# Performance work log

Hardware: AMD Instinct MI355X
Metric: run time of the kernel (lower is better)

Reference implementation:

```python
import jax, jax.numpy as jnp
from jax import lax


D_MODEL = 1024
BATCH = 16
SEQ = 4096
DEPTH = 2
DEC_BATCH = 2
DEC_SEQ = 16384

GRID_W = 64
HEAD_DIM = 64
NA_HEADS = 8
RW_HEADS = 8
NA_WIDTH = NA_HEADS * HEAD_DIM
RW_WIDTH = RW_HEADS * HEAD_DIM
MIX_WIDTH = NA_WIDTH + RW_WIDTH
WIN_ROWS_MAX = 8
WIN_COLS = 16
DECAY_LORA = 64
AAA_LORA = 64
GATE_LORA = 128
N_DIR = 2
RW_COLS = 3 * RW_WIDTH + N_DIR * DECAY_LORA + N_DIR * AAA_LORA + GATE_LORA
PROJ_WIDTH = 3 * NA_WIDTH + RW_COLS
D_FF = 2816
PLE_DIM = 256
NORM_EPS = 1e-6
LNX_EPS = 64e-5
DECAY_SCALE = 0.606531


def rms_norm(x, g):
    xf = x.astype(jnp.float32)
    y = xf * lax.rsqrt(jnp.mean(xf * xf, axis=-1, keepdims=True) + NORM_EPS)
    return (y * g.astype(jnp.float32)).astype(x.dtype)


def swiglu(x, wg, wu, wd):
    return (jax.nn.silu(x @ wg) * (x @ wu)) @ wd


def centred_shift_delta(u):
    prev = jnp.pad(u[:, :-1], ((0, 0), (1, 0), (0, 0)))
    nxt = jnp.pad(u[:, 1:], ((0, 0), (0, 1), (0, 0)))
    return 0.5 * (prev + nxt) - u


def neighbourhood_attention(q, k, v, rpb):
    B, T, _ = q.shape
    rows = T // GRID_W
    wr = min(WIN_ROWS_MAX, rows)
    scale = HEAD_DIM ** -0.5

    def grid(z):
        return z.reshape(B, rows, GRID_W, NA_HEADS, HEAD_DIM)

    qg = grid(q * scale)
    kg = grid(k)
    vg = grid(v)
    col = jnp.arange(GRID_W)
    col_start = jnp.clip(col - WIN_COLS // 2, 0, GRID_W - WIN_COLS)
    col_idx = col_start[:, None] + jnp.arange(WIN_COLS)[None, :]
    col_bias_idx = col_idx - col[:, None] + (WIN_COLS - 1)

    def one_row(args):
        i, q_row = args
        row_start = jnp.clip(i - wr // 2, 0, rows - wr)
        k_rows = lax.dynamic_slice_in_dim(kg, row_start, wr, axis=1)
        v_rows = lax.dynamic_slice_in_dim(vg, row_start, wr, axis=1)
        k_win = k_rows[:, :, col_idx]
        v_win = v_rows[:, :, col_idx]
        row_bias_idx = row_start + jnp.arange(wr) - i + (WIN_ROWS_MAX - 1)
        bias = rpb[:, row_bias_idx[:, None, None], col_bias_idx[None, :, :]]
        s = jnp.einsum('bjhd,bajchd->bhjac', q_row, k_win).astype(jnp.float32)
        s = s + jnp.transpose(bias, (0, 2, 1, 3)).astype(jnp.float32)[None]
        p = jax.nn.softmax(s.reshape(B, NA_HEADS, GRID_W, wr * WIN_COLS), axis=-1)
        p = p.reshape(B, NA_HEADS, GRID_W, wr, WIN_COLS).astype(v.dtype)
        return jnp.einsum('bhjac,bajchd->bjhd', p, v_win)

    o = lax.map(one_row, (jnp.arange(rows), jnp.moveaxis(qg, 1, 0)))
    return jnp.moveaxis(o, 0, 1).reshape(B, T, NA_WIDTH)


def wkv7_scan(r, w, k, v, a, b, reverse):
    T, B, H, N = r.shape

    def step(S, inp):
        r_t, w_t, k_t, v_t, a_t, b_t = inp
        sa = jnp.einsum('bhvk,bhk->bhv', S, a_t)
        S = S * w_t[:, :, None, :] + sa[..., None] * b_t[:, :, None, :] + v_t[..., None] * k_t[:, :, None, :]
        y = jnp.einsum('bhvk,bhk->bhv', S, r_t)
        return S, y

    S0 = jnp.zeros((B, H, N, N), jnp.float32)
    _, y = lax.scan(step, S0, (r, w, k, v, a, b), reverse=reverse)
    return y


def rwkv7_bidirectional(u, mu, w0, w_up, a0, a_up, g_up, k_k, k_a, r_k, lnx_w, lnx_b):
    B, T, _ = u.shape
    out_dtype = u.dtype
    u = (u + mu * centred_shift_delta(u)).astype(jnp.float32)
    r = u[..., 0:RW_WIDTH]
    k = u[..., RW_WIDTH:2 * RW_WIDTH]
    v = u[..., 2 * RW_WIDTH:3 * RW_WIDTH]
    lo = 3 * RW_WIDTH
    w_low = [u[..., lo + d * DECAY_LORA:lo + (d + 1) * DECAY_LORA] for d in range(N_DIR)]
    lo = lo + N_DIR * DECAY_LORA
    a_low = [u[..., lo + d * AAA_LORA:lo + (d + 1) * AAA_LORA] for d in range(N_DIR)]
    lo = lo + N_DIR * AAA_LORA
    g_low = u[..., lo:lo + GATE_LORA]

    def heads(z):
        return z.reshape(B, T, RW_HEADS, HEAD_DIM)

    def tmajor(z):
        return jnp.swapaxes(z, 0, 1)

    g = jax.nn.sigmoid(g_low) @ g_up.astype(jnp.float32)
    kk = heads(k * k_k)
    kk = kk / jnp.maximum(jnp.sqrt(jnp.sum(kk * kk, axis=-1, keepdims=True)), 1e-12)
    rh = heads(r)
    vh = heads(v)
    wkv = None
    bonus = None
    for d in range(N_DIR):
        z = w0[d] + jnp.tanh(w_low[d]) @ w_up[d]
        w = jnp.exp(-DECAY_SCALE * jax.nn.sigmoid(z.astype(jnp.float32)))
        a = jax.nn.sigmoid((a0[d] + a_low[d] @ a_up[d]).astype(jnp.float32))
        kd = heads(k * (1.0 + (a - 1.0) * k_a))
        ah = heads(a)
        y = wkv7_scan(tmajor(rh), tmajor(heads(w)), tmajor(kd), tmajor(vh), tmajor(-kk), tmajor(kk * ah), reverse=(d == 1))
        y = tmajor(y)
        bd = jnp.sum(rh * kd * r_k, axis=-1, keepdims=True) * vh
        wkv = y if wkv is None else wkv + y
        bonus = bd if bonus is None else bonus + bd
    mean = jnp.mean(wkv, axis=-1, keepdims=True)
    var = jnp.mean(jnp.square(wkv - mean), axis=-1, keepdims=True)
    yn = ((wkv - mean) * lax.rsqrt(var + LNX_EPS)).reshape(B, T, RW_WIDTH) * lnx_w + lnx_b
    out = (yn + bonus.reshape(B, T, RW_WIDTH)) * g
    return out.astype(out_dtype)


def encoder_trunk(x, p, w):
    h = x
    for i in range(DEPTH):
        h = h + 0.5 * swiglu(rms_norm(h, w['ffn1_norm'][i]), w['ffn1_wg'][i], w['ffn1_wu'][i], w['ffn1_wd'][i])
        n = rms_norm(h, w['mix_norm'][i])
        proj = n @ w['w_in'][i]
        q = proj[..., 0:NA_WIDTH]
        k = proj[..., NA_WIDTH:2 * NA_WIDTH]
        v = proj[..., 2 * NA_WIDTH:3 * NA_WIDTH]
        y_na = neighbourhood_attention(q, k, v, w['na_rpb'][i])
        y_rw = rwkv7_bidirectional(proj[..., 3 * NA_WIDTH:], w['rw_mu'][i], w['rw_w0'][i], w['rw_w_up'][i],
                                   w['rw_a0'][i], w['rw_a_up'][i], w['rw_g_up'][i], w['rw_k_k'][i],
                                   w['rw_k_a'][i], w['rw_r_k'][i], w['rw_lnx_w'][i], w['rw_lnx_b'][i])
        h = h + jnp.concatenate([y_na, y_rw], axis=-1) @ w['w_out'][i]
        h = h + 0.5 * swiglu(rms_norm(h, w['ffn2_norm'][i]), w['ffn2_wg'][i], w['ffn2_wu'][i], w['ffn2_wd'][i])
        gate = jax.nn.sigmoid(rms_norm(h, w['ple_norm'][i]) @ w['ple_gate'][i])
        h = h + gate * (p[i] @ w['ple_up'][i])
    return rms_norm(h, w['final_norm'])


def setup_inputs(seed: int = 0) -> dict:
    key = jax.random.key(seed)
    ks = jax.random.split(key, 40)
    f32 = jnp.float32

    def nrm(k, shape, scale):
        return jax.random.normal(k, shape, f32) * scale

    L = DEPTH
    return {
        'x_prompt': nrm(ks[0], (BATCH, SEQ, D_MODEL), 1.0),
        'x_sample': nrm(ks[1], (DEC_BATCH, DEC_SEQ, D_MODEL), 1.0),
        'p_prompt': nrm(ks[2], (DEPTH, BATCH, SEQ, PLE_DIM), 1.0),
        'p_sample': nrm(ks[3], (DEPTH, DEC_BATCH, DEC_SEQ, PLE_DIM), 1.0),
        'ffn1_norm': 1.0 + nrm(ks[4], (L, D_MODEL), 0.05),
        'ffn1_wg': nrm(ks[5], (L, D_MODEL, D_FF), D_MODEL ** -0.5),
        'ffn1_wu': nrm(ks[6], (L, D_MODEL, D_FF), D_MODEL ** -0.5),
        'ffn1_wd': nrm(ks[7], (L, D_FF, D_MODEL), D_FF ** -0.5),
        'mix_norm': 1.0 + nrm(ks[8], (L, D_MODEL), 0.05),
        'w_in': nrm(ks[9], (L, D_MODEL, PROJ_WIDTH), D_MODEL ** -0.5),
        'na_rpb': nrm(ks[10], (L, NA_HEADS, 2 * WIN_ROWS_MAX - 1, 2 * WIN_COLS - 1), 0.5),
        'rw_mu': jax.random.uniform(ks[11], (L, RW_COLS), f32),
        'rw_w0': -1.0 + nrm(ks[12], (L, N_DIR, RW_WIDTH), 1.5),
        'rw_w_up': nrm(ks[13], (L, N_DIR, DECAY_LORA, RW_WIDTH), 0.5 * DECAY_LORA ** -0.5),
        'rw_a0': nrm(ks[14], (L, N_DIR, RW_WIDTH), 0.5),
        'rw_a_up': nrm(ks[15], (L, N_DIR, AAA_LORA, RW_WIDTH), 0.5 * AAA_LORA ** -0.5),
        'rw_g_up': nrm(ks[16], (L, GATE_LORA, RW_WIDTH), GATE_LORA ** -0.5),
        'rw_k_k': 0.85 + nrm(ks[17], (L, RW_WIDTH), 0.05),
        'rw_k_a': 1.0 + nrm(ks[18], (L, RW_WIDTH), 0.05),
        'rw_r_k': nrm(ks[19], (L, RW_HEADS, HEAD_DIM), 0.1),
        'rw_lnx_w': 1.0 + nrm(ks[20], (L, RW_WIDTH), 0.05),
        'rw_lnx_b': nrm(ks[21], (L, RW_WIDTH), 0.01),
        'w_out': nrm(ks[22], (L, MIX_WIDTH, D_MODEL), MIX_WIDTH ** -0.5),
        'ffn2_norm': 1.0 + nrm(ks[23], (L, D_MODEL), 0.05),
        'ffn2_wg': nrm(ks[24], (L, D_MODEL, D_FF), D_MODEL ** -0.5),
        'ffn2_wu': nrm(ks[25], (L, D_MODEL, D_FF), D_MODEL ** -0.5),
        'ffn2_wd': nrm(ks[26], (L, D_FF, D_MODEL), D_FF ** -0.5),
        'ple_norm': 1.0 + nrm(ks[27], (L, D_MODEL), 0.05),
        'ple_gate': nrm(ks[28], (L, D_MODEL, D_MODEL), D_MODEL ** -0.5),
        'ple_up': nrm(ks[29], (L, PLE_DIM, D_MODEL), PLE_DIM ** -0.5),
        'final_norm': 1.0 + nrm(ks[30], (D_MODEL,), 0.05),
    }


def reference(x_prompt, x_sample, p_prompt, p_sample, ffn1_norm, ffn1_wg, ffn1_wu, ffn1_wd, mix_norm, w_in,
              na_rpb, rw_mu, rw_w0, rw_w_up, rw_a0, rw_a_up, rw_g_up, rw_k_k, rw_k_a, rw_r_k, rw_lnx_w,
              rw_lnx_b, w_out, ffn2_norm, ffn2_wg, ffn2_wu, ffn2_wd, ple_norm, ple_gate, ple_up, final_norm):
    weights = dict(ffn1_norm=ffn1_norm, ffn1_wg=ffn1_wg, ffn1_wu=ffn1_wu, ffn1_wd=ffn1_wd, mix_norm=mix_norm,
                   w_in=w_in, na_rpb=na_rpb, rw_mu=rw_mu, rw_w0=rw_w0, rw_w_up=rw_w_up, rw_a0=rw_a0,
                   rw_a_up=rw_a_up, rw_g_up=rw_g_up, rw_k_k=rw_k_k, rw_k_a=rw_k_a, rw_r_k=rw_r_k,
                   rw_lnx_w=rw_lnx_w, rw_lnx_b=rw_lnx_b, w_out=w_out, ffn2_norm=ffn2_norm, ffn2_wg=ffn2_wg,
                   ffn2_wu=ffn2_wu, ffn2_wd=ffn2_wd, ple_norm=ple_norm, ple_gate=ple_gate, ple_up=ple_up,
                   final_norm=final_norm)
    y_prompt = encoder_trunk(x_prompt, p_prompt, weights)
    y_sample = encoder_trunk(x_sample, p_sample, weights)
    return (y_prompt, y_sample)
```

## Files before the change

kernel.hip:

```cpp
#include <hip/hip_runtime.h>
#include <hip/hip_cooperative_groups.h>
#include <cstdio>
#include <cstdint>
namespace cg = cooperative_groups;
#ifndef PHM
#define PHM 0xFFFF
#endif
#define PH(k) ((PHM >> (k)) & 1)

#define LAS __attribute__((address_space(3)))
typedef _Float16 h16;
typedef _Float16 h16x2 __attribute__((ext_vector_type(2)));
typedef _Float16 h16x4 __attribute__((ext_vector_type(4)));
typedef _Float16 h16x8 __attribute__((ext_vector_type(8)));
typedef _Float16 h16x8a __attribute__((ext_vector_type(8), may_alias));
typedef float f32x2 __attribute__((ext_vector_type(2)));
typedef float f32x4 __attribute__((ext_vector_type(4)));
typedef float f32x16 __attribute__((ext_vector_type(16)));
typedef unsigned u32x2 __attribute__((ext_vector_type(2)));
typedef unsigned u32x4 __attribute__((ext_vector_type(4)));
typedef unsigned u32x4a __attribute__((ext_vector_type(4), may_alias));

constexpr int D = 1024, FF = 2816, MP = 65536, MS = 32768, M = MP + MS, TP = 4096, TS = 16384, PLE = 256;
constexpr int NPROJ = 3584;
// ... 362 lines not shown
constexpr int NA_BTOFF = 2 * 512 * NA_PITCH;
__device__ __forceinline__ void na_item(const Args& a, int layer, int item, LAS unsigned char* lds, int tid, int lane, int wave) {
    int tok0, i, rows;
    if (item < 1024) { tok0 = (item >> 6) * TP; i = item & 63; rows = 64; } else { const int it2 = item - 1024; tok0 = MP + (it2 >> 8) * TS; i = it2 & 255; rows = 256; }
    int rs = i - 4; rs = rs < 0 ? 0 : (rs > rows - 8 ? rows - 8 : rs);
    unsigned char* ws = a.ws; const int g = item < 1024 ? 0 : 1;
    h16* MIX = GB_MIX(g); const h16* KNA = GB_KNA(g); const h16* VNA = GB_VNA(g);
    const float* rpb = a.in[I_RPB] + (size_t)layer * 8 * 15 * 31;
    const int wtok0 = tok0 + rs * 64;
    const int j = lane, aw = wave;
    const int tokq = tok0 + i * 64 + j;
    int cs = j - 8; cs = cs < 0 ? 0 : (cs > 48 ? 48 : cs);
    const int l31 = lane & 31, half = lane >> 5;
    LAS float* bt = (LAS float*)(lds + NA_BTOFF) + wave * 128;
    bt[lane] = 0.f; bt[64 + lane] = 0.f;
    u32x4 kreg[8], vreg[8];
    const size_t kvoff = (size_t)(wtok0 + (tid >> 3)) * 512 + (tid & 7) * 8;
#pragma unroll
    for (int it = 0; it < 8; ++it) { kreg[it] = *(const u32x4*)(KNA + kvoff + (size_t)it * (64 * 512)); vreg[it] = *(const u32x4*)(VNA + kvoff + (size_t)it * (64 * 512)); }
#pragma unroll 1
    for (int h = 0; h < 8; ++h) {
#pragma unroll
        for (int it = 0; it < 8; ++it) { const int key = (tid >> 3) + 64 * it, ch = tid & 7;
            *(LAS u32x4*)(lds + key * NA_PITCH + ch * 16) = kreg[it]; *(LAS u32x4*)(lds + NA_VOFF + key * NA_PITCH + ch * 16) = vreg[it]; }
        h16x8 qf[2][4];
#pragma unroll
        for (int nt = 0; nt < 2; ++nt)
#pragma unroll
            for (int ks = 0; ks < 4; ++ks) qf[nt][ks] = *(const h16x8*)(MIX + (size_t)(tok0 + i * 64 + l31 + 32 * nt) * 1024 + h * 64 + 16 * ks + 8 * half);
        if (lane < 31) bt[48 + lane] = rpb[((size_t)h * 15 + (rs + aw - i + 7)) * 31 + lane];
        __syncthreads();
        if (h + 1 < 8) {
#pragma unroll
            for (int it = 0; it < 8; ++it) { kreg[it] = *(const u32x4*)(KNA + kvoff + (size_t)it * (64 * 512) + (h + 1) * 64); vreg[it] = *(const u32x4*)(VNA + kvoff + (size_t)it * (64 * 512) + (h + 1) * 64); }
        }
        f32x16 acc[2][2];
#pragma unroll
        for (int mt = 0; mt < 2; ++mt)
#pragma unroll
            for (int nt = 0; nt < 2; ++nt)
#pragma unroll
                for (int r = 0; r < 16; ++r) acc[mt][nt][r] = 0.f;
#pragma unroll
        for (int mt = 0; mt < 2; ++mt)
#pragma unroll
            for (int ks = 0; ks < 4; ++ks) {
                const h16x8 kf = *(const LAS h16x8*)(lds + (aw * 64 + 32 * mt + l31) * NA_PITCH + (16 * ks + 8 * half) * 2);
                acc[mt][0] = __builtin_amdgcn_mfma_f32_32x32x16_f16(kf, qf[0][ks], acc[mt][0], 0, 0, 0);
                acc[mt][1] = __builtin_amdgcn_mfma_f32_32x32x16_f16(kf, qf[1][ks], acc[mt][1], 0, 0, 0);
            }
        float mxq[2], lq[2];
#pragma unroll
        for (int nt = 0; nt < 2; ++nt) {
            const int qc = l31 + 32 * nt; int csq = qc - 8; csq = csq < 0 ? 0 : (csq > 48 ? 48 : csq);
            const int dlt = 4 * half - csq;
            const LAS float* bq = bt + (48 + 15 + 4 * half - qc - 32);
            float m = -3.0e38f;
#pragma unroll
            for (int mt = 0; mt < 2; ++mt)
#pragma unroll
                for (int r = 0; r < 16; ++r) { const int kr = (r & 3) + 8 * (r >> 2) + 32 * mt;
                    const float sv = acc[mt][nt][r] + bq[32 + kr]; const bool ok = (unsigned)(dlt + kr) < 16u; const float sm = ok ? sv : -1.0e30f; acc[mt][nt][r] = sm; m = fmaxf(m, sm); }
            { const auto sw = __builtin_amdgcn_permlane32_swap(__builtin_bit_cast(unsigned, m), __builtin_bit_cast(unsigned, m), false, false); const unsigned s0 = sw[0], s1 = sw[1]; m = fmaxf(__builtin_bit_cast(float, s0), __builtin_bit_cast(float, s1)); }
            float l = 0.f;
#pragma unroll
            for (int mt = 0; mt < 2; ++mt)
#pragma unroll
                for (int r = 0; r < 16; ++r) { const float p = __expf(acc[mt][nt][r] - m); acc[mt][nt][r] = p; l += p; }
            { const auto sw = __builtin_amdgcn_permlane32_swap(__builtin_bit_cast(unsigned, l), __builtin_bit_cast(unsigned, l), false, false); const unsigned s0 = sw[0], s1 = sw[1]; l = __builtin_bit_cast(float, s0) + __builtin_bit_cast(float, s1); }
            mxq[nt] = m; lq[nt] = l;
        }
        h16x8 pf[2][2][2];
#pragma unroll
        for (int kt = 0; kt < 2; ++kt)
#pragma unroll
            for (int nt = 0; nt < 2; ++nt)
#pragma unroll
                for (int sx = 0; sx < 2; ++sx)
#pragma unroll
                    for (int e = 0; e < 8; ++e) pf[kt][nt][sx][e] = (h16)acc[kt][nt][8 * sx + e];
        f32x16 o[2][2];
#pragma unroll
        for (int dm = 0; dm < 2; ++dm)
#pragma unroll
            for (int nt = 0; nt < 2; ++nt)
#pragma unroll
                for (int r = 0; r < 16; ++r) o[dm][nt][r] = 0.f;
#pragma unroll
        for (int dm = 0; dm < 2; ++dm)
#pragma unroll
            for (int kt = 0; kt < 2; ++kt)
#pragma unroll
                for (int sx = 0; sx < 2; ++sx) {
                    h16x8 vf;
                    const LAS unsigned char* vb = lds + NA_VOFF + (aw * 64 + 32 * kt + 16 * sx + 4 * half) * NA_PITCH + (l31 + 32 * dm) * 2;
#pragma unroll
                    for (int e = 0; e < 8; ++e) vf[e] = *(const LAS h16*)(vb + ((e & 3) + 8 * (e >> 2)) * NA_PITCH);
                    o[dm][0] = __builtin_amdgcn_mfma_f32_32x32x16_f16(vf, pf[kt][0][sx], o[dm][0], 0, 0, 0);
                    o[dm][1] = __builtin_amdgcn_mfma_f32_32x32x16_f16(vf, pf[kt][1][sx], o[dm][1], 0, 0, 0);
                }
        __syncthreads();
#pragma unroll
        for (int nt = 0; nt < 2; ++nt) {
            LAS float* part = (LAS float*)lds + (size_t)(aw * 64 + l31 + 32 * nt) * NA_PP;
#pragma unroll
            for (int dm = 0; dm < 2; ++dm)
#pragma unroll
                for (int r = 0; r < 16; ++r) part[(r & 3) + 8 * (r >> 2) + 4 * half + 32 * dm] = o[dm][nt][r];
            if (half == 0) { part[64] = mxq[nt]; part[65] = lq[nt]; }
        }
        __syncthreads();
        {
            const int jq = tid & 63, e8 = tid >> 6;
            float mw[8], M_ = -3.0e38f;
#pragma unroll
            for (int w = 0; w < 8; ++w) { mw[w] = ((const LAS float*)lds)[(size_t)(w * 64 + jq) * NA_PP + 64]; M_ = fmaxf(M_, mw[w]); }
            float L = 0.f, ov[8];
#pragma unroll
            for (int e = 0; e < 8; ++e) ov[e] = 0.f;
#pragma unroll
            for (int w = 0; w < 8; ++w) { const float f = __expf(mw[w] - M_); const LAS float* pw = (const LAS float*)lds + (size_t)(w * 64 + jq) * NA_PP; L += f * pw[65];
#pragma unroll
                for (int e = 0; e < 8; ++e) ov[e] += f * pw[e8 * 8 + e]; }
            const float inv = 1.0f / L;
            u32x4 w4; w4.x = pk2h(ov[0] * inv, ov[1] * inv); w4.y = pk2h(ov[2] * inv, ov[3] * inv); w4.z = pk2h(ov[4] * inv, ov[5] * inv); w4.w = pk2h(ov[6] * inv, ov[7] * inv);
            *(u32x4*)(MIX + (size_t)(tok0 + i * 64 + jq) * 1024 + h * 64 + e8 * 8) = w4;
        }
        __syncthreads();
    }
}

__device__ __forceinline__ float shiftmix(const h16* base, size_t stride, int t, int T, float mu) {
    const float c = (float)base[0];
    const float p = (t > 0) ? (float)*(base - stride) : 0.f;
    const float n = (t < T - 1) ? (float)*(base + stride) : 0.f;
    return c + mu * (0.5f * (p + n) - c);
}
constexpr int SC_CH = 32;
constexpr int SC_OPB = SC_CH * 6 * 64 * 4;
constexpr int SC_YOFF = 2 * SC_OPB;
constexpr int SC_YB = SC_CH * 64 * 4;
constexpr int SC_XOFF = SC_YOFF + 2 * SC_YB;
constexpr int SC_ZOFF = SC_XOFF + 8192;
static_assert(SC_ZOFF + 4 * 4096 <= LDS_BYTES, "scan LDS");
__device__ __forceinline__ float wave_sum_fast(float v) {
    v = row16_sum(v);
    { const auto r = __builtin_amdgcn_permlane16_swap(__builtin_bit_cast(unsigned, v), __builtin_bit_cast(unsigned, v), false, false);
      const unsigned r0 = r[0], r1 = r[1]; v = __builtin_bit_cast(float, r0) + __builtin_bit_cast(float, r1); }
    { const auto r = __builtin_amdgcn_permlane32_swap(__builtin_bit_cast(unsigned, v), __builtin_bit_cast(unsigned, v), false, false);
      const unsigned r0 = r[0], r1 = r[1]; v = __builtin_bit_cast(float, r0) + __builtin_bit_cast(float, r1); }
    return v;
}
__device__ __forceinline__ float mix3(h16 p, h16 c, h16 n, float mu) { const float cf = (float)c; return cf + mu * (0.5f * ((float)p + (float)n) - cf); }
struct ScanWin { float r[10], k[10], v[10], wl[10], al[10]; };
__device__ __forceinline__ float mix3f(float p, float c, float n, float mu) { return c + mu * (0.5f * (p + n) - c); }
template <int R>
__device__ __forceinline__ void scan_flush(LAS unsigned char* lds, int cf, int pw, int lane, int d, int T, int tok0, int h, int rowbase, h16* Yf, h16* Yb) {
    const LAS float* yb = (const LAS float*)(lds + SC_YOFF + (cf & 1) * SC_YB);
    const int s = pw * 8 + (lane >> 3); const int g = cf * SC_CH + s; const int t = d ? (T - 1 - g) : g;
    if (R == 4) {
        const int r8 = (lane & 7) * 8;
        const f32x4 y0 = *(const LAS f32x4*)(yb + s * 64 + r8), y1 = *(const LAS f32x4*)(yb + s * 64 + r8 + 4);
        u32x4 w4; w4.x = pk2h(y0.x, y0.y); w4.y = pk2h(y0.z, y0.w); w4.z = pk2h(y1.x, y1.y); w4.w = pk2h(y1.z, y1.w);
        if (d == 0) *(u32x4*)(Yf + (size_t)(tok0 + t) * 1024 + 512 + h * 64 + r8) = w4; else *(u32x4*)(Yb + (size_t)(tok0 + t) * 512 + h * 64 + r8) = w4;
    } else {
        const int r4 = (lane & 7) * 4;
        const f32x4 y0 = *(const LAS f32x4*)(yb + s * 32 + r4);
        u32x2 w2; w2.x = pk2h(y0.x, y0.y); w2.y = pk2h(y0.z, y0.w);
        if (d == 0) *(u32x2*)(Yf + (size_t)(tok0 + t) * 1024 + 512 + h * 64 + rowbase + r4) = w2; else *(u32x2*)(Yb + (size_t)(tok0 + t) * 512 + h * 64 + rowbase + r4) = w2;
    }
}
template <int R>
__device__ __forceinline__ void scan_item(const Args& a, int layer, int q, int rowhalf, LAS unsigned char* lds, int tid, int lane, int wave) {
    int tok0, T, h, d;
    if (q < 32) { tok0 = MP + (q >> 4) * TS; T = TS; h = (q >> 1) & 7; d = q & 1; } else { const int q2 = q - 32; tok0 = (q2 >> 4) * TP; T = TP; h = (q2 >> 1) & 7; d = q2 & 1; }
    const int nch = T / SC_CH, rowbase = rowhalf * 16 * R;
    unsigned char* ws = a.ws; const int g = q < 32 ? 1 : 0;
    const h16* RR = GB_RR(g); const h16* RK = GB_RK(g); const h16* RV = GB_RV(g); const h16* LOWS = GB_LOWS(g);
    h16* Yf = GB_MIX(g); h16* Yb = GB_YB(g); float* BSC = GB_BSC(g);
    const size_t l = (size_t)layer;
    if (wave >= 4) {
        const int pw = wave - 4, j = lane, col = h * 64 + j;
        const float* mu = a.in[I_MU] + l * 1920;
        const float mu_r = mu[col], mu_k = mu[512 + col], mu_v = mu[1024 + col], mu_wl = mu[1536 + d * 64 + j], mu_al = mu[1536 + 128 + d * 64 + j];
        const float k_k = a.in[I_KK][l * 512 + col], k_a = a.in[I_KA][l * 512 + col], r_k = a.in[I_RK][l * 512 + col];
        const float w0 = a.in[I_W0][(l * 2 + d) * 512 + col], a0 = a.in[I_A0][(l * 2 + d) * 512 + col];
        h16x8 bw[4][2], ba[4][2];
        { const int n = lane & 15, kg = lane >> 4;
          const float* wu = a.in[I_WUP] + ((l * 2 + d) * 64 + 8 * kg) * 512 + h * 64 + n; const float* au = a.in[I_AUP] + ((l * 2 + d) * 64 + 8 * kg) * 512 + h * 64 + n;
#pragma unroll
          for (int ks = 0; ks < 2; ++ks) {
#pragma unroll
              for (int e = 0; e < 8; ++e) {
                  const float w_0 = wu[0], w_1 = wu[16], w_2 = wu[32], w_3 = wu[48], a_0 = au[0], a_1 = au[16], a_2 = au[32], a_3 = au[48];
                  wu += 512; au += 512; asm volatile("" : "+v"(wu), "+v"(au));
                  bw[0][ks][e] = (h16)w_0; bw[1][ks][e] = (h16)w_1; bw[2][ks][e] = (h16)w_2; bw[3][ks][e] = (h16)w_3;
                  ba[0][ks][e] = (h16)a_0; ba[1][ks][e] = (h16)a_1; ba[2][ks][e] = (h16)a_2; ba[3][ks][e] = (h16)a_3; }
              wu += 24 * 512; au += 24 * 512; asm volatile("" : "+v"(wu), "+v"(au)); } }
        LAS float* zl = (LAS float*)(lds + SC_ZOFF + pw * 4096);
        LAS unsigned char* xsb = lds + SC_XOFF + pw * 2048;
        ScanWin cur, nxt;
#define SCAN_LOAD_WIN(W_, cp_) do { const int g0_ = (cp_) * SC_CH + pw * 8; \
            _Pragma("unroll") for (int w = 0; w < 10; ++w) { const int tt = d ? (T - 1 - g0_) + 1 - w : g0_ - 1 + w; const bool ok = (tt >= 0) && (tt < T); const size_t tok = (size_t)(tok0 + (ok ? tt : 0)); \
                const h16 z_ = (h16)0.f; const h16 r_ = RR[tok * 512 + col], k_ = RK[tok * 512 + col], v_ = RV[tok * 512 + col], wl_ = LOWS[tok * 384 + d * 64 + j], al_ = LOWS[tok * 384 + 128 + d * 64 + j]; \
                W_.r[w] = (float)(ok ? r_ : z_); W_.k[w] = (float)(ok ? k_ : z_); W_.v[w] = (float)(ok ? v_ : z_); W_.wl[w] = (float)(ok ? wl_ : z_); W_.al[w] = (float)(ok ? al_ : z_); } } while (0)
        SCAN_LOAD_WIN(cur, 0);
        for (int c = -1; c < nch; ++c) {
            if (c >= 1) scan_flush<R>(lds, c - 1, pw, lane, d, T, tok0, h, rowbase, Yf, Yb);
            if (c + 1 < nch) {
                const int cp = c + 1; LAS float* op = (LAS float*)(lds + (cp & 1) * SC_OPB);
                if (c + 2 < nch) SCAN_LOAD_WIN(nxt, c + 2);
                float bsv = 0.f;
#pragma unroll
                for (int s8 = 0; s8 < 8; ++s8) {
                    const float wl = mix3f(cur.wl[s8], cur.wl[s8 + 1], cur.wl[s8 + 2], mu_wl);
                    const float al = mix3f(cur.al[s8], cur.al[s8 + 1], cur.al[s8 + 2], mu_al);
                    const float e2 = __expf(2.0f * wl); const float th = 1.0f - 2.0f * __builtin_amdgcn_rcpf(e2 + 1.0f);
                    LAS h16* xs = (LAS h16*)(xsb + s8 * 256);
                    xs[j] = (h16)th; xs[64 + j] = (h16)al;
                }
                {
                    const LAS unsigned char* xr = xsb + (lane & 7) * 256 + (lane >> 4) * 16;
                    const h16x8 xw0 = *(const LAS h16x8a*)(xr), xw1 = *(const LAS h16x8a*)(xr + 64), xa0 = *(const LAS h16x8a*)(xr + 128), xa1 = *(const LAS h16x8a*)(xr + 192);
                    f32x4 accw[4], acca[4];
#pragma unroll
                    for (int nt = 0; nt < 4; ++nt) {
                        accw[nt] = __builtin_amdgcn_mfma_f32_16x16x32_f16(xw0, bw[nt][0], (f32x4){0.f, 0.f, 0.f, 0.f}, 0, 0, 0);
                        accw[nt] = __builtin_amdgcn_mfma_f32_16x16x32_f16(xw1, bw[nt][1], accw[nt], 0, 0, 0);
                        acca[nt] = __builtin_amdgcn_mfma_f32_16x16x32_f16(xa0, ba[nt][0], (f32x4){0.f, 0.f, 0.f, 0.f}, 0, 0, 0);
                        acca[nt] = __builtin_amdgcn_mfma_f32_16x16x32_f16(xa1, ba[nt][1], acca[nt], 0, 0, 0); }
                    if (lane < 32) {
                        LAS float* zw = zl + (4 * (lane >> 4)) * 64 + (lane & 15);
#pragma unroll
                        for (int nt = 0; nt < 4; ++nt)
#pragma unroll
                            for (int r = 0; r < 4; ++r) { zw[r * 64 + 16 * nt] = accw[nt][r]; zw[512 + r * 64 + 16 * nt] = acca[nt][r]; }
                    }
                }
#pragma unroll
                for (int s8 = 0; s8 < 8; ++s8) {
                    const int s = pw * 8 + s8; const int g = cp * SC_CH + s; const int t = d ? (T - 1 - g) : g; const size_t tok = (size_t)(tok0 + t);
                    const float rr = mix3f(cur.r[s8], cur.r[s8 + 1], cur.r[s8 + 2], mu_r);
                    const float kk0 = mix3f(cur.k[s8], cur.k[s8 + 1], cur.k[s8 + 2], mu_k);
                    const float vv = mix3f(cur.v[s8], cur.v[s8 + 1], cur.v[s8 + 2], mu_v);
                    const float z = w0 + zl[s8 * 64 + j], az = a0 + zl[512 + s8 * 64 + j];
                    const float wdec = __expf(-0.606531f * sigmoidf_(z)); const float av = sigmoidf_(az);
                    float kk = kk0 * k_k; const float n2 = wave_sum_fast(kk * kk); kk = kk * __builtin_amdgcn_rsqf(fmaxf(n2, 1e-24f));
                    const float kd = kk0 * (1.0f + (av - 1.0f) * k_a); const float bb = kk * av;
                    const float bs = wave_sum_fast(rr * kd * r_k);
                    bsv = (lane == s8) ? bs : bsv;
                    LAS float* o = op + s * 384 + j;
                    o[0] = -kk; o[64] = wdec; o[128] = bb; o[192] = kd; o[256] = rr; o[320] = vv;
                }
                if (lane < 8 && rowhalf == 0) { const int gs = cp * SC_CH + pw * 8 + lane; const int t = d ? (T - 1 - gs) : gs; BSC[((size_t)(tok0 + t) * 8 + h) * 2 + d] = bsv; }
                cur = nxt;
            }
            __syncthreads();
        }
        scan_flush<R>(lds, nch - 1, pw, lane, d, T, tok0, h, rowbase, Yf, Yb);
#undef SCAN_LOAD_WIN
    } else {
        constexpr int RL = R / 2;
        const int ri = lane >> 3, ci = lane & 7;
        const int yrow = wave * 8 * RL + ri * RL, vrow = rowbase + yrow;
        f32x2 S[RL][4];
#pragma unroll
        for (int i = 0; i < RL; ++i)
#pragma unroll
            for (int c2 = 0; c2 < 4; ++c2) S[i][c2] = (f32x2){0.f, 0.f};
        typedef float vecR __attribute__((ext_vector_type(RL)));
        __syncthreads();
        for (int c = 0; c < nch; ++c) {
            const LAS f32x4* op = (const LAS f32x4*)(lds + (c & 1) * SC_OPB);
            LAS float* yb = (LAS float*)(lds + SC_YOFF + (c & 1) * SC_YB);
            f32x4 a0 = op[2 * ci], a1 = op[2 * ci + 1], w0 = op[16 + 2 * ci], w1 = op[17 + 2 * ci], b0 = op[32 + 2 * ci], b1 = op[33 + 2 * ci];
            f32x4 k0 = op[48 + 2 * ci], k1 = op[49 + 2 * ci], r0 = op[64 + 2 * ci], r1 = op[65 + 2 * ci]; vecR v4 = *(const LAS vecR*)((const LAS float*)op + 320 + vrow);
#pragma unroll 4
            for (int s = 0; s < SC_CH; ++s) {
                const LAS f32x4* on = op + (s + 1) * 96;
                const f32x4 na0 = on[2 * ci], na1 = on[2 * ci + 1], nw0 = on[16 + 2 * ci], nw1 = on[17 + 2 * ci], nb0 = on[32 + 2 * ci], nb1 = on[33 + 2 * ci];
                const f32x4 nk0 = on[48 + 2 * ci], nk1 = on[49 + 2 * ci], nr0 = on[64 + 2 * ci], nr1 = on[65 + 2 * ci]; const vecR nv4 = *(const LAS vecR*)((const LAS float*)on + 320 + vrow);
                const f32x2 av[4] = {{a0.x, a0.y}, {a0.z, a0.w}, {a1.x, a1.y}, {a1.z, a1.w}}, wv[4] = {{w0.x, w0.y}, {w0.z, w0.w}, {w1.x, w1.y}, {w1.z, w1.w}};
                const f32x2 bv[4] = {{b0.x, b0.y}, {b0.z, b0.w}, {b1.x, b1.y}, {b1.z, b1.w}}, kv[4] = {{k0.x, k0.y}, {k0.z, k0.w}, {k1.x, k1.y}, {k1.z, k1.w}};
                const f32x2 rv[4] = {{r0.x, r0.y}, {r0.z, r0.w}, {r1.x, r1.y}, {r1.z, r1.w}};
                float sa[RL];
#pragma unroll
                for (int i = 0; i < RL; ++i) { f32x2 p = S[i][0] * av[0]; p = S[i][1] * av[1] + p; p = S[i][2] * av[2] + p; p = S[i][3] * av[3] + p;
                    float t = p.x + p.y; t += dpp_f<0xB1>(t); t += dpp_f<0x4E>(t); t += dpp_f<0x141>(t); sa[i] = t; }
                vecR y;
#pragma unroll
                for (int i = 0; i < RL; ++i) { const f32x2 sa2 = {sa[i], sa[i]}, v2 = {v4[i], v4[i]};
#pragma unroll
                    for (int c2 = 0; c2 < 4; ++c2) S[i][c2] = S[i][c2] * wv[c2] + sa2 * bv[c2] + v2 * kv[c2];
                    f32x2 p = S[i][0] * rv[0]; p = S[i][1] * rv[1] + p; p = S[i][2] * rv[2] + p; p = S[i][3] * rv[3] + p;
                    float t = p.x + p.y; t += dpp_f<0xB1>(t); t += dpp_f<0x4E>(t); t += dpp_f<0x141>(t); y[i] = t; }
                if (ci == 0) *(LAS vecR*)(yb + s * (32 * RL) + yrow) = y;
                a0 = na0; a1 = na1; w0 = nw0; w1 = nw1; b0 = nb0; b1 = nb1; k0 = nk0; k1 = nk1; r0 = nr0; r1 = nr1; v4 = nv4;
            }
            __syncthreads();
        }
    }
}

__device__ __forceinline__ void rwpost_tile(const Args& a, int layer, int tile, LAS unsigned char* lds, int tid, int lane, int wave, const h16x2 (&gup)[64]) {
    const size_t l = (size_t)layer; const int col = tid, h = wave;
    const int m0 = tile * 64; int tok0s, T; if (m0 < MP) { T = TP; tok0s = (m0 / TP) * TP; } else { T = TS; tok0s = MP + ((m0 - MP) / TS) * TS; }
    unsigned char* ws = a.ws; const int g = m0 < MP ? 0 : 1;
    const h16* LOWS = GB_LOWS(g); const h16* RV = GB_RV(g); h16* MIX = GB_MIX(g); const h16* Yb = GB_YB(g); const float* BSC = GB_BSC(g);
    const float* mu = a.in[I_MU] + l * 1920;
    LAS h16* G = (LAS h16*)lds;
    { const int c = tid & 127; const float mug = mu[1536 + 256 + c];
#pragma unroll 4
      for (int e = tid; e < 64 * 128; e += NTHREADS) { const int tk = e >> 7; const int m = m0 + tk; const int t = m - tok0s;
        const float gl = shiftmix(LOWS + (size_t)m * 384 + 256 + c, 384, t, T, mug); G[e] = (h16)sigmoidf_(gl); } }
    const float mu_v = mu[1024 + col], lw = a.in[I_LNW][l * 512 + col], lb = a.in[I_LNB][l * 512 + col];
    __syncthreads();
#pragma unroll 1
    for (int tk0 = 0; tk0 < 64; tk0 += 8) {
        h16 ym[8], yb[8], rv[10]; float b0[8], b1[8];
#pragma unroll
        for (int w = 0; w < 10; ++w) { const int m = m0 + tk0 - 1 + w; const int t = m - tok0s; const bool ok = (t >= 0) && (t < T); const h16 v = RV[(size_t)(ok ? m : m0) * 512 + col]; rv[w] = ok ? v : (h16)0.f; }
#pragma unroll
        for (int jj = 0; jj < 8; ++jj) { const size_t m = (size_t)(m0 + tk0 + jj); ym[jj] = MIX[m * 1024 + 512 + col]; yb[jj] = Yb[m * 512 + col]; b0[jj] = BSC[(m * 8 + h) * 2]; b1[jj] = BSC[(m * 8 + h) * 2 + 1]; }
#pragma unroll
        for (int jj = 0; jj < 8; ++jj) {
            const int tk = tk0 + jj; const size_t m = (size_t)(m0 + tk);
            float gg = 0.f;
#pragma unroll
            for (int c8 = 0; c8 < 16; ++c8) { const u32x4 x = *(const LAS u32x4a*)((const LAS unsigned char*)G + tk * 256 + c8 * 16);
                gg = dot8w(x, gup[c8 * 4 + 0], gup[c8 * 4 + 1], gup[c8 * 4 + 2], gup[c8 * 4 + 3], gg); }
            const float wkv = (float)ym[jj] + (float)yb[jj];
            const float mean = wave_sum_fast(wkv) * (1.0f / 64.0f); const float dv = wkv - mean; const float var = wave_sum_fast(dv * dv) * (1.0f / 64.0f);
            const float yn = dv * __builtin_amdgcn_rsqf(var + 64e-5f) * lw + lb;
            const float vv = mix3(rv[jj], rv[jj + 1], rv[jj + 2], mu_v);
            MIX[m * 1024 + 512 + col] = (h16)((yn + (b0[jj] + b1[jj]) * vv) * gg);
        }
    }
    __syncthreads();
}

#define STAGE_ARGS const Args& args, int layer, int g, int nb, int cb, LAS unsigned char* lds
#define FRESH_TID int tid = threadIdx.x; asm volatile("" : "+v"(tid)); const int lane = tid & 63, wave = __builtin_amdgcn_readfirstlane(tid >> 6); (void)lane; (void)wave;
__device__ __forceinline__ int g_rows(int g) { return g ? MS : MP; }
__device__ __forceinline__ int g_pm0(int g) { return g ? MP / 256 : 0; }
template <class Epi> __device__ __forceinline__ void run_gemm(LAS unsigned char* lds, const h16* A, int lda, const h16* Bt, int N, int K, int g, int nb, int cb, const Epi& E, int tid) {
    pg8::Gemm gm{A, Bt, g_rows(g), N, K, lda}; pg8::StaticOrder S; S.init(g_rows(g), N, nb, cb, g_pm0(g)); pg8::gemm_phase(lds, gm, S, E, tid);
}
__device__ __forceinline__ void st_ffn_up(STAGE_ARGS, int which) {
    FRESH_TID unsigned char* ws = args.ws; const h16* W = (const h16*)(ws + WS_W);
    pg8::EpiSwiglu E{GB_ACT(g), (const float*)(ws + (which ? WS_SSA : WS_SSB))};
    run_gemm(lds, which ? GB_H16(g) : GB_H16B(g), D, W + (which ? W_FFN2U : W_FFN1U), 2 * FF, D, g, nb, cb, E, tid);
}
__device__ __forceinline__ void st_ffn_down(STAGE_ARGS, int which) {
    FRESH_TID unsigned char* ws = args.ws; const h16* W = (const h16*)(ws + WS_W); float* out = args.out;
    const bool first = (which == 0 && layer == 0);
    const float* rp = first ? args.in[I_XP] : (const float*)out; const float* rsm = first ? args.in[I_XS] - (size_t)MP * D : (const float*)out;
    pg8::EpiResid E{rp, rsm, out, GB_H16(g), (float*)(ws + WS_SSA), 0.5f};
    run_gemm(lds, GB_ACT(g), FF, W + (which ? W_FFN2D : W_FFN1D), D, FF, g, nb, cb, E, tid);
}
__device__ __forceinline__ void st_win(STAGE_ARGS) {
    FRESH_TID unsigned char* ws = args.ws; const h16* W = (const h16*)(ws + WS_W);
    pg8::EpiProj E{GB_MIX(g), GB_KNA(g), (size_t)512 * g_rows(g), GB_LOWS(g), (const float*)(ws + WS_SSA)};
    run_gemm(lds, GB_H16(g), D, W + W_IN, NPROJ, D, g, nb, cb, E, tid);
}
__device__ __forceinline__ void st_wout(STAGE_ARGS) {
    FRESH_TID unsigned char* ws = args.ws; const h16* W = (const h16*)(ws + WS_W); float* out = args.out;
    pg8::EpiResid E{out, out, out, GB_H16(g), (float*)(ws + WS_SSA), 1.0f};
    run_gemm(lds, GB_MIX(g), D, W + W_OUT, D, D, g, nb, cb, E, tid);
}
__device__ __forceinline__ void st_pu(STAGE_ARGS) {
    FRESH_TID unsigned char* ws = args.ws; const h16* W = (const h16*)(ws + WS_W);
    int kpu = PLE; asm volatile("" : "+s"(kpu));
    pg8::EpiPU E{GB_PU(g)};
    run_gemm(lds, GB_P16(g), kpu, W + W_UP, D, kpu, g, nb, cb, E, tid);
}
__device__ __forceinline__ void st_ple(STAGE_ARGS) {
    FRESH_TID unsigned char* ws = args.ws; const h16* W = (const h16*)(ws + WS_W); float* out = args.out;
    pg8::EpiPle E{out, GB_H16B(g), (float*)(ws + WS_SSB), (const float*)(ws + WS_SSA), GB_PU(g)};
    run_gemm(lds, GB_H16(g), D, W + W_GATE, D, D, g, nb, cb, E, tid);
}
__device__ __forceinline__ void st_rwpost(STAGE_ARGS) {
    FRESH_TID const int t0 = g ? MP / 64 : 0, nt = g_rows(g) / 64;
    h16x2 gup[64];
    { const float* gu = args.in[I_GUP] + (size_t)layer * 128 * 512 + tid;
#pragma unroll
      for (int i2 = 0; i2 < 64; ++i2) { const float g0 = gu[0], g1 = gu[512]; gu += 1024; asm volatile("" : "+v"(gu)); gup[i2] = (h16x2){(h16)g0, (h16)g1}; } }
    for (int tile = cb; tile < nt; tile += nb) rwpost_tile(args, layer, t0 + tile, lds, tid, lane, wave, gup);
}
__device__ __forceinline__ void st_convp(STAGE_ARGS) { FRESH_TID convert_p(args, layer, g, nb, cb, tid); }

__device__ __forceinline__ void sub_sync(unsigned* ctr, unsigned target) {
    asm volatile("s_waitcnt vmcnt(0) lgkmcnt(0)" ::: "memory");
    __syncthreads();
    if (threadIdx.x == 0) {
        __builtin_amdgcn_fence(__ATOMIC_RELEASE, "agent"); asm volatile("s_waitcnt vmcnt(0)" ::: "memory");
        __hip_atomic_fetch_add(ctr, 1u, __ATOMIC_RELAXED, __HIP_MEMORY_SCOPE_AGENT);
        while (__hip_atomic_load(ctr, __ATOMIC_RELAXED, __HIP_MEMORY_SCOPE_AGENT) < target) __builtin_amdgcn_s_sleep(2);
    }
    __syncthreads();
    __builtin_amdgcn_fence(__ATOMIC_ACQUIRE, "agent"); asm volatile("s_waitcnt vmcnt(0)" ::: "memory");
}

constexpr int NSB = 32;
__global__ void __launch_bounds__(NTHREADS, 2) fwd_megakernel(Args args) {
    extern __shared__ __attribute__((aligned(16))) unsigned char lds_raw[];
    LAS unsigned char* lds = (LAS unsigned char*)lds_raw;
    cg::grid_group grid = cg::this_grid();
    const int bid = blockIdx.x, G = gridDim.x;
    const int NPB = G - NSB, pb = bid - NSB;
    unsigned* ctr = (unsigned*)(args.ws + WS_CTR);
    if (bid == 0 && threadIdx.x == 0) __hip_atomic_store(ctr, 0u, __ATOMIC_RELAXED, __HIP_MEMORY_SCOPE_AGENT);
    unsigned sbt = 0;
#define SUBSYNC() do { sbt += (unsigned)NPB; sub_sync(ctr, sbt); } while (0)

    for (int layer = 0; layer < 2; ++layer) {
        { FRESH_TID phase_convert(args, layer, lds, tid, lane, wave, bid, G); }
        grid_sync(grid);
        st_ffn_up(args, layer, 1, G, bid, lds, 0); grid_sync(grid);
        st_ffn_down(args, layer, 1, G, bid, lds, 0); grid_sync(grid);
        st_win(args, layer, 1, G, bid, lds); grid_sync(grid);
        if (bid < NSB) {
            FRESH_TID scan_item<4>(args, layer, bid, 0, lds, tid, lane, wave);
        } else {
            st_ffn_up(args, layer, 0, NPB, pb, lds, 0); SUBSYNC();
            st_ffn_down(args, layer, 0, NPB, pb, lds, 0); SUBSYNC();
            st_win(args, layer, 0, NPB, pb, lds); SUBSYNC();
            { FRESH_TID
              scan_item<4>(args, layer, 32 + pb, 0, lds, tid, lane, wave); __syncthreads();
              if (pb < 2 * (256 - NPB)) { scan_item<2>(args, layer, 32 + NPB + (pb >> 1), pb & 1, lds, tid, lane, wave); __syncthreads(); }
              else { for (int it = pb - 2 * (256 - NPB); it < 1536; it += NPB - 2 * (256 - NPB)) na_item(args, layer, it, lds, tid, lane, wave); } }
            SUBSYNC();
            st_rwpost(args, layer, 0, NPB, pb, lds); SUBSYNC();
            st_wout(args, layer, 0, NPB, pb, lds); SUBSYNC();
            st_ffn_up(args, layer, 0, NPB, pb, lds, 1);
        }
        grid_sync(grid);
        st_rwpost(args, layer, 1, G, bid, lds); st_ffn_down(args, layer, 0, G, bid, lds, 1); st_convp(args, layer, 0, G, bid, lds); grid_sync(grid);
        st_wout(args, layer, 1, G, bid, lds); st_pu(args, layer, 0, G, bid, lds); grid_sync(grid);
        st_ffn_up(args, layer, 1, G, bid, lds, 1); st_ple(args, layer, 0, G, bid, lds); grid_sync(grid);
        st_ffn_down(args, layer, 1, G, bid, lds, 1); st_convp(args, layer, 1, G, bid, lds); grid_sync(grid);
        st_pu(args, layer, 1, G, bid, lds); grid_sync(grid);
        st_ple(args, layer, 1, G, bid, lds); grid_sync(grid);
    }
    {
        FRESH_TID
        const float* SSB = (const float*)(args.ws + WS_SSB); float* out = args.out;
        const int gw = bid * NWAVES + wave, NGW = G * NWAVES; const f32x4* gm = (const f32x4*)args.in[I_FINAL] + lane;
        f32x4 gv[4];
#pragma unroll
        for (int j = 0; j < 4; ++j) gv[j] = gm[64 * j];
        for (int m = gw; m < M; m += 2 * NGW) {
            const int m2 = m + NGW;
            const float rs = row_rstd(SSB, m), rs2 = row_rstd(SSB, m2); f32x4* o = (f32x4*)(out + (size_t)m * D) + lane; f32x4* o2 = (f32x4*)(out + (size_t)m2 * D) + lane;
            f32x4 v[4], v2[4];
#pragma unroll
            for (int j = 0; j < 4; ++j) { v[j] = o[64 * j]; v2[j] = o2[64 * j]; }
#pragma unroll
            for (int j = 0; j < 4; ++j) { o[64 * j] = v[j] * rs * gv[j]; o2[64 * j] = v2[j] * rs2 * gv[j]; }
        }
    }
}

extern "C" void kernel_launch(void* const* d_in, const int* in_sizes, int n_in, void* d_out, int out_size, void* d_ws, size_t ws_size, hipStream_t stream) {
    static int grid = 0;
    if (grid == 0) {
        if (n_in != N_IN || out_size != M * D || ws_size < WS_END) { fprintf(stderr, "kernel_launch: unexpected shapes (n_in %d, out %d, ws %zu)\n", n_in, out_size, ws_size); grid = -1; return; }
        int dev = 0, cus = 0, per_cu = 0;
        (void)hipGetDevice(&dev); (void)hipDeviceGetAttribute(&cus, hipDeviceAttributeMultiprocessorCount, dev);
        (void)hipFuncSetAttribute((const void*)fwd_megakernel, hipFuncAttributeMaxDynamicSharedMemorySize, LDS_BYTES);
        (void)hipOccupancyMaxActiveBlocksPerMultiprocessor(&per_cu, (const void*)fwd_megakernel, NTHREADS, LDS_BYTES);
        if (per_cu < 1) fprintf(stderr, "kernel_launch: occupancy query says %d blocks per CU\n", per_cu);
        grid = cus;
        if (grid != 256) fprintf(stderr, "kernel_launch: grid %d (expected 256)\n", grid);
        if (grid <= NSB + 64) { fprintf(stderr, "kernel_launch: grid too small\n"); grid = -1; return; }
    }
    if (grid < 0) return;
    Args a{};
    for (int i = 0; i < N_IN; ++i) a.in[i] = (const float*)d_in[i];
    a.out = (float*)d_out; a.ws = (unsigned char*)d_ws;
    void* kargs[] = {&a};
    hipError_t e = hipLaunchCooperativeKernel((const void*)fwd_megakernel, dim3(grid), dim3(NTHREADS), kargs, LDS_BYTES, stream);
    if (e != hipSuccess) fprintf(stderr, "kernel_launch: cooperative launch failed: %s\n", hipGetErrorString(e));
}
```

Measured before the change: 17.03 ms.

## Compute rwpost gate projection with MFMA instead of scalar dot products

Replaces the per-thread scalar dot8 loop that computed the gate-LoRA up-projection (64 tokens x 128 -> 512) with 16x16x32 f16 MFMA tiles, with B fragments held in registers. The thread-to-element mapping changes to the MFMA layout, so each lane handles 4 rows x 4 column tiles and the layer-norm reductions become 16-lane row sums. The aim is to remove the large ALU cost of the gate dot products and the big gup register array, at the price of more scattered global loads for RV, MIX and Yb.

```diff
diff --git a/kernel.hip b/kernel.hip
--- a/kernel.hip
+++ b/kernel.hip
@@ -688,8 +688,8 @@
     }
 }
 
-__device__ __forceinline__ void rwpost_tile(const Args& a, int layer, int tile, LAS unsigned char* lds, int tid, int lane, int wave, const h16x2 (&gup)[64]) {
-    const size_t l = (size_t)layer; const int col = tid, h = wave;
+__device__ __forceinline__ void rwpost_tile(const Args& a, int layer, int tile, LAS unsigned char* lds, int tid, int lane, int wave, const h16x8 (&bg)[4][4]) {
+    const size_t l = (size_t)layer; const int h = wave, n16 = lane & 15, g4 = lane >> 4;
     const int m0 = tile * 64; int tok0s, T; if (m0 < MP) { T = TP; tok0s = (m0 / TP) * TP; } else { T = TS; tok0s = MP + ((m0 - MP) / TS) * TS; }
     unsigned char* ws = a.ws; const int g = m0 < MP ? 0 : 1;
     const h16* LOWS = GB_LOWS(g); const h16* RV = GB_RV(g); h16* MIX = GB_MIX(g); const h16* Yb = GB_YB(g); const float* BSC = GB_BSC(g);
@@ -699,27 +699,44 @@
 #pragma unroll 4
       for (int e = tid; e < 64 * 128; e += NTHREADS) { const int tk = e >> 7; const int m = m0 + tk; const int t = m - tok0s;
         const float gl = shiftmix(LOWS + (size_t)m * 384 + 256 + c, 384, t, T, mug); G[e] = (h16)sigmoidf_(gl); } }
-    const float mu_v = mu[1024 + col], lw = a.in[I_LNW][l * 512 + col], lb = a.in[I_LNB][l * 512 + col];
+    float muv[4], lw[4], lb[4];
+#pragma unroll
+    for (int nt = 0; nt < 4; ++nt) { const int col = wave * 64 + 16 * nt + n16; muv[nt] = mu[1024 + col]; lw[nt] = a.in[I_LNW][l * 512 + col]; lb[nt] = a.in[I_LNB][l * 512 + col]; }
     __syncthreads();
 #pragma unroll 1
-    for (int tk0 = 0; tk0 < 64; tk0 += 8) {
-        h16 ym[8], yb[8], rv[10]; float b0[8], b1[8];
-#pragma unroll
-        for (int w = 0; w < 10; ++w) { const int m = m0 + tk0 - 1 + w; const int t = m - tok0s; const bool ok = (t >= 0) && (t < T); const h16 v = RV[(size_t)(ok ? m : m0) * 512 + col]; rv[w] = ok ? v : (h16)0.f; }
-#pragma unroll
-        for (int jj = 0; jj < 8; ++jj) { const size_t m = (size_t)(m0 + tk0 + jj); ym[jj] = MIX[m * 1024 + 512 + col]; yb[jj] = Yb[m * 512 + col]; b0[jj] = BSC[(m * 8 + h) * 2]; b1[jj] = BSC[(m * 8 + h) * 2 + 1]; }
-#pragma unroll
-        for (int jj = 0; jj < 8; ++jj) {
-            const int tk = tk0 + jj; const size_t m = (size_t)(m0 + tk);
-            float gg = 0.f;
-#pragma unroll
-            for (int c8 = 0; c8 < 16; ++c8) { const u32x4 x = *(const LAS u32x4a*)((const LAS unsigned char*)G + tk * 256 + c8 * 16);
-                gg = dot8w(x, gup[c8 * 4 + 0], gup[c8 * 4 + 1], gup[c8 * 4 + 2], gup[c8 * 4 + 3], gg); }
-            const float wkv = (float)ym[jj] + (float)yb[jj];
-            const float mean = wave_sum_fast(wkv) * (1.0f / 64.0f); const float dv = wkv - mean; const float var = wave_sum_fast(dv * dv) * (1.0f / 64.0f);
-            const float yn = dv * __builtin_amdgcn_rsqf(var + 64e-5f) * lw + lb;
-            const float vv = mix3(rv[jj], rv[jj + 1], rv[jj + 2], mu_v);
-            MIX[m * 1024 + 512 + col] = (h16)((yn + (b0[jj] + b1[jj]) * vv) * gg);
+    for (int mt = 0; mt < 4; ++mt) {
+        const int tk0 = 16 * mt + 4 * g4;
+        h16 ym[4][4], yb[4][4], rv[6][4]; float b0[4], b1[4];
+#pragma unroll
+        for (int w = 0; w < 6; ++w) { const int m = m0 + tk0 - 1 + w; const int t = m - tok0s; const bool ok = (t >= 0) && (t < T);
+#pragma unroll
+            for (int nt = 0; nt < 4; ++nt) { const h16 v = RV[(size_t)(ok ? m : m0) * 512 + wave * 64 + 16 * nt + n16]; rv[w][nt] = ok ? v : (h16)0.f; } }
+#pragma unroll
+        for (int r = 0; r < 4; ++r) { const size_t m = (size_t)(m0 + tk0 + r); b0[r] = BSC[(m * 8 + h) * 2]; b1[r] = BSC[(m * 8 + h) * 2 + 1];
+#pragma unroll
+            for (int nt = 0; nt < 4; ++nt) { const int col = wave * 64 + 16 * nt + n16; ym[r][nt] = MIX[m * 1024 + 512 + col]; yb[r][nt] = Yb[m * 512 + col]; } }
+        f32x4 acc[4];
+#pragma unroll
+        for (int nt = 0; nt < 4; ++nt) acc[nt] = (f32x4){0.f, 0.f, 0.f, 0.f};
+#pragma unroll
+        for (int ks = 0; ks < 4; ++ks) {
+            const h16x8 af = *(const LAS h16x8a*)((const LAS unsigned char*)G + (16 * mt + n16) * 256 + (32 * ks + 8 * g4) * 2);
+#pragma unroll
+            for (int nt = 0; nt < 4; ++nt) acc[nt] = __builtin_amdgcn_mfma_f32_16x16x32_f16(af, bg[nt][ks], acc[nt], 0, 0, 0);
+        }
+#pragma unroll
+        for (int r = 0; r < 4; ++r) {
+            const size_t m = (size_t)(m0 + tk0 + r);
+            float wkv[4]; float sm = 0.f;
+#pragma unroll
+            for (int nt = 0; nt < 4; ++nt) { wkv[nt] = (float)ym[r][nt] + (float)yb[r][nt]; sm += wkv[nt]; }
+            const float mean = row16_sum(sm) * (1.0f / 64.0f); float sq = 0.f;
+#pragma unroll
+            for (int nt = 0; nt < 4; ++nt) { wkv[nt] -= mean; sq += wkv[nt] * wkv[nt]; }
+            const float rstd = __builtin_amdgcn_rsqf(row16_sum(sq) * (1.0f / 64.0f) + 64e-5f); const float bsum = b0[r] + b1[r];
+#pragma unroll
+            for (int nt = 0; nt < 4; ++nt) { const float yn = wkv[nt] * rstd * lw[nt] + lb[nt]; const float vv = mix3(rv[r][nt], rv[r + 1][nt], rv[r + 2][nt], muv[nt]);
+                MIX[m * 1024 + 512 + wave * 64 + 16 * nt + n16] = (h16)((yn + bsum * vv) * acc[nt][r]); }
         }
     }
     __syncthreads();
@@ -766,12 +783,16 @@
     run_gemm(lds, GB_H16(g), D, W + W_GATE, D, D, g, nb, cb, E, tid);
 }
 __device__ __forceinline__ void st_rwpost(STAGE_ARGS) {
-    FRESH_TID const int t0 = g ? MP / 64 : 0, nt = g_rows(g) / 64;
-    h16x2 gup[64];
-    { const float* gu = args.in[I_GUP] + (size_t)layer * 128 * 512 + tid;
-#pragma unroll
-      for (int i2 = 0; i2 < 64; ++i2) { const float g0 = gu[0], g1 = gu[512]; gu += 1024; asm volatile("" : "+v"(gu)); gup[i2] = (h16x2){(h16)g0, (h16)g1}; } }
-    for (int tile = cb; tile < nt; tile += nb) rwpost_tile(args, layer, t0 + tile, lds, tid, lane, wave, gup);
+    FRESH_TID const int t0 = g ? MP / 64 : 0, nt_ = g_rows(g) / 64;
+    h16x8 bg[4][4];
+    { const float* gu = args.in[I_GUP] + (size_t)layer * 128 * 512 + (size_t)(8 * (lane >> 4)) * 512 + wave * 64 + (lane & 15);
+#pragma unroll
+      for (int ks = 0; ks < 4; ++ks) {
+#pragma unroll
+          for (int e = 0; e < 8; ++e) { const float g_0 = gu[0], g_1 = gu[16], g_2 = gu[32], g_3 = gu[48]; gu += 512; asm volatile("" : "+v"(gu));
+              bg[0][ks][e] = (h16)g_0; bg[1][ks][e] = (h16)g_1; bg[2][ks][e] = (h16)g_2; bg[3][ks][e] = (h16)g_3; }
+          gu += 24 * 512; asm volatile("" : "+v"(gu)); } }
+    for (int tile = cb; tile < nt_; tile += nb) rwpost_tile(args, layer, t0 + tile, lds, tid, lane, wave, bg);
 }
 __device__ __forceinline__ void st_convp(STAGE_ARGS) { FRESH_TID convert_p(args, layer, g, nb, cb, tid); }
 
```

After: 16.53 ms. 2.9% less time.
